# Kernel optimization log

Measured on AMD Instinct MI355X. Metric: run time of the kernel, lower is better.

Reference implementation:

```python
"""Hybrid autoregressive decoder trunk (DEPTH layers).

Each layer (pre-RMSNorm before every sub-layer, plain residual adds):
  1. h += 1/2 * SwiGLU_1(norm(h))                        (macaron first half-step)
  2. h += W_out [ S5-SSM group | Diff-attention group ]   (parallel head groups reading one
     normalised input through ONE combined input projection; outputs concatenated)
  3. h += CrossAttn(norm(h), norm(mem))                   (4 heads into 256 memory tokens)
  4. h += 1/2 * SwiGLU_2(norm(h))                        (macaron second half-step)
final RMSNorm.

Inputs: x (BATCH, SEQ, D_MODEL), mem (BATCH, MEM_LEN, D_MODEL), per-layer parameters stacked
along a leading DEPTH axis, one T5 relative-bias table (NUM_BUCKETS, DIFF_HEADS) shared by all layers.
Output: (BATCH, SEQ, D_MODEL).
"""
import math
import jax, jax.numpy as jnp
from jax import lax


D_MODEL = 1024
BATCH = 4
SEQ = 8192
DEPTH = 2

MEM_LEN = 256
SSM_WIDTH = D_MODEL // 2
SSM_GROUP = 16
SSM_GROUPS = SSM_WIDTH // SSM_GROUP
SSM_STATE = 64
DIFF_WIDTH = D_MODEL - SSM_WIDTH
DIFF_HEADS = 4
DIFF_V_DIM = DIFF_WIDTH // DIFF_HEADS
DIFF_QK_DIM = DIFF_V_DIM // 2
MIX_WIDTH = SSM_WIDTH + DIFF_WIDTH
IN_PROJ_WIDTH = SSM_WIDTH + 3 * DIFF_WIDTH
XATTN_HEADS = 4
XATTN_HEAD_DIM = D_MODEL // XATTN_HEADS
D_FF = ((8 * D_MODEL // 3 + 127) // 128) * 128
NUM_BUCKETS = 32
MAX_DISTANCE = 128
Q_BLOCK = 128
EPS = 1e-6


def rms_norm(x, gain):
    x32 = x.astype(jnp.float32)
    y = x32 * lax.rsqrt(jnp.mean(x32 * x32, axis=-1, keepdims=True) + EPS)
    return (y * gain.astype(jnp.float32)).astype(x.dtype)


def swiglu(x, w_gate, w_up, w_down):
    return (jax.nn.silu(x @ w_gate) * (x @ w_up)) @ w_down


def rel_bucket(rel):
    """T5 unidirectional bucket of distance rel = q_pos - k_pos (negative -> bucket 0, masked later)."""
    n = jnp.maximum(rel, 0)
    max_exact = NUM_BUCKETS // 2
    n_f = jnp.maximum(n, 1).astype(jnp.float32)
    large = max_exact + (jnp.log(n_f / max_exact) / math.log(MAX_DISTANCE / max_exact)
                         * (NUM_BUCKETS - max_exact)).astype(jnp.int32)
    large = jnp.minimum(large, NUM_BUCKETS - 1)
    return jnp.where(n < max_exact, n, large)


def s5_scan(u, lam_re, lam_im, b_re, b_im, c_re, c_im, d, log_dt):
    """u: (B, L, G, H) real. Complex diagonal state (G, P) per group, ZOH discretisation.
    Returns Re(C state) + D * u, shape (B, L, G, H), float32."""
    f32 = jnp.float32
    u32 = u.astype(f32)
    lam = lax.complex(jnp.minimum(lam_re.astype(f32), -1e-4), lam_im.astype(f32))
    dt = jnp.exp(log_dt.astype(f32))[:, None]
    lam_bar = jnp.exp(lam * dt)
    b = lax.complex(b_re.astype(f32), b_im.astype(f32))
    b_bar = ((lam_bar - 1.0) / lam)[:, :, None] * b
    bu = jnp.einsum('gph,blgh->blgp', b_bar, u32.astype(jnp.complex64))
    a = jnp.broadcast_to(lam_bar, (1, u.shape[1]) + lam_bar.shape)

    def combine(e_i, e_j):
        a_i, b_i = e_i
        a_j, b_j = e_j
        return a_j * a_i, a_j * b_i + b_j

    _, states = lax.associative_scan(combine, (a, bu), axis=1)
    c = lax.complex(c_re.astype(f32), c_im.astype(f32))
    return jnp.real(jnp.einsum('ghp,blgp->blgh', c, states)) + d.astype(f32) * u32


def diff_attention(q, k, v, lam, rel_bias):
    """Causal differential attention swept over 128-query blocks.
    q, k: (B, L, H, 2, dqk); v: (B, L, H, dv); lam scalar; rel_bias (NUM_BUCKETS, H)."""
    f32 = jnp.float32
    B, L = q.shape[0], q.shape[1]
    nb = L // Q_BLOCK
    scale = DIFF_QK_DIM ** -0.5
    k32 = k.astype(f32)
    v32 = v.astype(f32)
    q_blocks = q.astype(f32).reshape(B, nb, Q_BLOCK, DIFF_HEADS, 2, DIFF_QK_DIM).transpose(1, 0, 2, 3, 4, 5)
    starts = jnp.arange(nb, dtype=jnp.int32) * Q_BLOCK
    k_pos = jnp.arange(L, dtype=jnp.int32)
    table = rel_bias.astype(f32)

    def block(args):
        qb, start = args
        rel = (start + jnp.arange(Q_BLOCK, dtype=jnp.int32))[:, None] - k_pos[None, :]
        bias = table[rel_bucket(rel)].transpose(2, 0, 1)
        s = jnp.einsum('bqhmd,bkhmd->bhmqk', qb, k32) * scale + bias[None, :, None]
        s = jnp.where(rel >= 0, s, -jnp.inf)
        p = jax.nn.softmax(s, axis=-1)
        a = p[:, :, 0] - lam * p[:, :, 1]
        return jnp.einsum('bhqk,bkhe->bqhe', a, v32)

    out = lax.map(block, (q_blocks, starts))
    return out.transpose(1, 0, 2, 3, 4).reshape(B, L, DIFF_HEADS, DIFF_V_DIM)


def hybrid_mixer(u, w_in, lam_re, lam_im, b_re, b_im, c_re, c_im, d, log_dt, w_glu, b_glu,
                 ssm_out_norm, lq1, lk1, lq2, lk2, subln, w_out, rel_bias, lam_init):
    f32 = jnp.float32
    B, L, _ = u.shape
    z = u @ w_in
    o0 = SSM_WIDTH
    ssm_in = z[..., :o0].reshape(B, L, SSM_GROUPS, SSM_GROUP)
    q = z[..., o0:o0 + DIFF_WIDTH].reshape(B, L, DIFF_HEADS, 2, DIFF_QK_DIM)
    k = z[..., o0 + DIFF_WIDTH:o0 + 2 * DIFF_WIDTH].reshape(B, L, DIFF_HEADS, 2, DIFF_QK_DIM)
    v = z[..., o0 + 2 * DIFF_WIDTH:].reshape(B, L, DIFF_HEADS, DIFF_V_DIM)

    y = s5_scan(ssm_in, lam_re, lam_im, b_re, b_im, c_re, c_im, d, log_dt).reshape(B, L, SSM_WIDTH)
    y = jax.nn.gelu(y).astype(u.dtype) @ w_glu + b_glu
    y_val, y_gate = jnp.split(y, 2, axis=-1)
    y_ssm = rms_norm(y_val * jax.nn.sigmoid(y_gate), ssm_out_norm)

    lam = (jnp.exp(jnp.sum(lq1.astype(f32) * lk1.astype(f32)))
           - jnp.exp(jnp.sum(lq2.astype(f32) * lk2.astype(f32))) + lam_init)
    o = diff_attention(q, k, v, lam, rel_bias)
    o = rms_norm(o, subln) * (1.0 - lam_init)
    y_attn = o.reshape(B, L, DIFF_WIDTH).astype(u.dtype)

    return jnp.concatenate([y_ssm.astype(u.dtype), y_attn], axis=-1) @ w_out


def memory_cross_attention(hq, m, wq, wkv, wo):
    f32 = jnp.float32
    B, L, _ = hq.shape
    q = (hq @ wq).reshape(B, L, XATTN_HEADS, XATTN_HEAD_DIM)
    kv = (m @ wkv).reshape(B, m.shape[1], 2, XATTN_HEADS, XATTN_HEAD_DIM)
    s = jnp.einsum('bqhd,bkhd->bhqk', q.astype(f32), kv[:, :, 0].astype(f32)) * XATTN_HEAD_DIM ** -0.5
    p = jax.nn.softmax(s, axis=-1)
    o = jnp.einsum('bhqk,bkhd->bqhd', p, kv[:, :, 1].astype(f32)).astype(hq.dtype)
    return o.reshape(B, L, D_MODEL) @ wo


def setup_inputs(seed: int = 0) -> dict:
    key = jax.random.key(seed)
    ks = jax.random.split(key, 40)
    f32 = jnp.float32

    def nrm(k, shape, scale):
        return jax.random.normal(k, shape, f32) * scale

    def gain(k, shape):
        return 1.0 + 0.01 * jax.random.normal(k, shape, f32)

    Lr, D, F, G, P, H = DEPTH, D_MODEL, D_FF, SSM_GROUPS, SSM_STATE, SSM_GROUP
    lam_im0 = jnp.broadcast_to(math.pi * jnp.arange(P, dtype=f32), (Lr, G, P))
    return {
        "x": nrm(ks[0], (BATCH, SEQ, D), 1.0),
        "mem": nrm(ks[1], (BATCH, MEM_LEN, D), 1.0),
        "rel_bias": nrm(ks[2], (NUM_BUCKETS, DIFF_HEADS), 0.5),
        "ffn1_norm": gain(ks[3], (Lr, D)),
        "ffn1_w_gate": nrm(ks[4], (Lr, D, F), D ** -0.5),
        "ffn1_w_up": nrm(ks[5], (Lr, D, F), D ** -0.5),
        "ffn1_w_down": nrm(ks[6], (Lr, F, D), F ** -0.5),
        "mix_norm": gain(ks[7], (Lr, D)),
        "w_in": nrm(ks[8], (Lr, D, IN_PROJ_WIDTH), D ** -0.5),
        "ssm_lambda_re": -0.5 + 0.01 * jax.random.normal(ks[9], (Lr, G, P), f32),
        "ssm_lambda_im": lam_im0 + 0.01 * jax.random.normal(ks[10], (Lr, G, P), f32),
        "ssm_b_re": nrm(ks[11], (Lr, G, P, H), (2.0 * H) ** -0.5),
        "ssm_b_im": nrm(ks[12], (Lr, G, P, H), (2.0 * H) ** -0.5),
        "ssm_c_re": nrm(ks[13], (Lr, G, H, P), (2.0 * P) ** -0.5),
        "ssm_c_im": nrm(ks[14], (Lr, G, H, P), (2.0 * P) ** -0.5),
        "ssm_d": nrm(ks[15], (Lr, G, H), 1.0),
        "ssm_log_dt": jax.random.uniform(ks[16], (Lr, G), f32, math.log(1e-3), math.log(1e-1)),
        "ssm_w_glu": nrm(ks[17], (Lr, SSM_WIDTH, 2 * SSM_WIDTH), SSM_WIDTH ** -0.5),
        "ssm_b_glu": nrm(ks[18], (Lr, 2 * SSM_WIDTH), 0.01),
        "ssm_out_norm": gain(ks[19], (Lr, SSM_WIDTH)),
        "diff_lambda_q1": nrm(ks[20], (Lr, DIFF_QK_DIM), 0.1),
        "diff_lambda_k1": nrm(ks[21], (Lr, DIFF_QK_DIM), 0.1),
        "diff_lambda_q2": nrm(ks[22], (Lr, DIFF_QK_DIM), 0.1),
        "diff_lambda_k2": nrm(ks[23], (Lr, DIFF_QK_DIM), 0.1),
        "diff_subln": gain(ks[24], (Lr, DIFF_V_DIM)),
        "w_out": nrm(ks[25], (Lr, MIX_WIDTH, D), MIX_WIDTH ** -0.5),
        "xattn_norm": gain(ks[26], (Lr, D)),
        "mem_norm": gain(ks[27], (Lr, D)),
        "xattn_wq": nrm(ks[28], (Lr, D, D), D ** -0.5),
        "xattn_wkv": nrm(ks[29], (Lr, D, 2 * D), D ** -0.5),
        "xattn_wo": nrm(ks[30], (Lr, D, D), D ** -0.5),
        "ffn2_norm": gain(ks[31], (Lr, D)),
        "ffn2_w_gate": nrm(ks[32], (Lr, D, F), D ** -0.5),
        "ffn2_w_up": nrm(ks[33], (Lr, D, F), D ** -0.5),
        "ffn2_w_down": nrm(ks[34], (Lr, F, D), F ** -0.5),
        "final_norm": gain(ks[35], (D,)),
    }


def reference(x, mem, rel_bias, ffn1_norm, ffn1_w_gate, ffn1_w_up, ffn1_w_down, mix_norm, w_in,
              ssm_lambda_re, ssm_lambda_im, ssm_b_re, ssm_b_im, ssm_c_re, ssm_c_im, ssm_d,
              ssm_log_dt, ssm_w_glu, ssm_b_glu, ssm_out_norm, diff_lambda_q1, diff_lambda_k1,
              diff_lambda_q2, diff_lambda_k2, diff_subln, w_out, xattn_norm, mem_norm, xattn_wq,
              xattn_wkv, xattn_wo, ffn2_norm, ffn2_w_gate, ffn2_w_up, ffn2_w_down, final_norm):
    h = x
    for l in range(DEPTH):
        lam_init = 0.8 - 0.6 * math.exp(-0.3 * l)
        h = h + 0.5 * swiglu(rms_norm(h, ffn1_norm[l]), ffn1_w_gate[l], ffn1_w_up[l], ffn1_w_down[l])
        h = h + hybrid_mixer(rms_norm(h, mix_norm[l]), w_in[l], ssm_lambda_re[l], ssm_lambda_im[l],
                             ssm_b_re[l], ssm_b_im[l], ssm_c_re[l], ssm_c_im[l], ssm_d[l],
                             ssm_log_dt[l], ssm_w_glu[l], ssm_b_glu[l], ssm_out_norm[l],
                             diff_lambda_q1[l], diff_lambda_k1[l], diff_lambda_q2[l],
                             diff_lambda_k2[l], diff_subln[l], w_out[l], rel_bias, lam_init)
        h = h + memory_cross_attention(rms_norm(h, xattn_norm[l]), rms_norm(mem, mem_norm[l]),
                                       xattn_wq[l], xattn_wkv[l], xattn_wo[l])
        h = h + 0.5 * swiglu(rms_norm(h, ffn2_norm[l]), ffn2_w_gate[l], ffn2_w_up[l], ffn2_w_down[l])
    return rms_norm(h, final_norm)
```

## Files before the change

kernel.hip:

```cpp
#include <hip/hip_runtime.h>
#include <hip/hip_cooperative_groups.h>
#include <cstdio>
#include <cstdint>
namespace cg = cooperative_groups;

#define LAS __attribute__((address_space(3)))
typedef unsigned short bf16_t;
typedef short bf16x8 __attribute__((ext_vector_type(8)));
typedef float f32x4 __attribute__((ext_vector_type(4)));
typedef float f32x2 __attribute__((ext_vector_type(2)));
typedef unsigned u32x4 __attribute__((ext_vector_type(4)));
typedef unsigned u32x2 __attribute__((ext_vector_type(2)));
typedef __bf16 bf16x2_t __attribute__((ext_vector_type(2)));

#ifndef PROBE
#define PROBE 0
#endif
#ifndef DEBUG_CHECK
#define DEBUG_CHECK 0
#endif

constexpr int D = 1024, BATCH = 4, SEQ = 8192, T = BATCH * SEQ, DEPTH = 2, MEM = 256, FF = 2816;
constexpr int SSMW = 512, NG = 32, NP = 64, CH = 32  , NCH = SEQ / CH  , UPW = 640  ;
constexpr float EPS = 1e-6f, LOG2E = 1.4426950408889634f;
// ... 19 lines not shown
constexpr int LDS_RED = 131072; constexpr int LDS_XB = 131072 + 8192;

struct Args { const float* in[36]; float* out; unsigned char* ws; };
typedef const __attribute__((address_space(4))) Args* KArgsP;
#define KARGS() ({ KArgsP _p = (KArgsP)__builtin_amdgcn_kernarg_segment_ptr(); asm volatile("" : "+s"(_p)); _p; })

__device__ __forceinline__ unsigned cvtpk(float lo, float hi) { f32x2 v = {lo, hi}; bf16x2_t b = __builtin_convertvector(v, bf16x2_t); return __builtin_bit_cast(unsigned, b); }
__device__ __forceinline__ float bf2f(bf16_t x) { return __uint_as_float((unsigned)x << 16); }
__device__ __forceinline__ float wave_sum(float v) {
#pragma unroll
    for (int o = 1; o < 64; o <<= 1) v += __shfl_xor(v, o);
    return v;
}
__device__ __forceinline__ float fq_sum(float v) { v += __shfl_xor(v, 16); v += __shfl_xor(v, 32); return v; }
__device__ __forceinline__ float max3f(float a, float b, float c) { float r; asm("v_max3_f32 %0, %1, %2, %3" : "=v"(r) : "v"(a), "v"(b), "v"(c)); return r; }
__device__ __forceinline__ float xl_max(float v) {
    u32x2 r = __builtin_amdgcn_permlane32_swap(__float_as_uint(v), __float_as_uint(v), false, false); v = fmaxf(__uint_as_float(r[0]), __uint_as_float(r[1]));
    r = __builtin_amdgcn_permlane16_swap(__float_as_uint(v), __float_as_uint(v), false, false); return fmaxf(__uint_as_float(r[0]), __uint_as_float(r[1]));
}
__device__ __forceinline__ float fq_max(float v) { v = fmaxf(v, __shfl_xor(v, 16)); v = fmaxf(v, __shfl_xor(v, 32)); return v; }
__device__ __forceinline__ u32x4 pack8(f32x4 a, f32x4 b) { u32x4 w; w.x = cvtpk(a[0], a[1]); w.y = cvtpk(a[2], a[3]); w.z = cvtpk(b[0], b[1]); w.w = cvtpk(b[2], b[3]); return w; }
__device__ __forceinline__ float fast_exp2(float x) { return __builtin_amdgcn_exp2f(x); }
__device__ __forceinline__ float fast_rcp(float x) { return __builtin_amdgcn_rcpf(x); }
__device__ __forceinline__ float sigmoidf_(float x) { return fast_rcp(1.f + fast_exp2(-x * LOG2E)); }


__device__ __forceinline__ float ss_sum16(const float* ss16, int row) {
    const f32x4* p = (const f32x4*)(ss16 + (size_t)row * 16); const f32x4 a = p[0], b = p[1], c = p[2], d = p[3];
    return (((a[0] + a[1]) + (a[2] + a[3])) + ((b[0] + b[1]) + (b[2] + b[3]))) + (((c[0] + c[1]) + (c[2] + c[3])) + ((d[0] + d[1]) + (d[2] + d[3])));
}
#define XB_TMO      128
#define XB_XCNT(j)  (256  + 64 * (j))
#define XB_XSUB(j)  (1280 + 64 * (j))
// ... 475 lines not shown
                xr = nr; xi = ni;
            }
        }
        __syncthreads();
    }
};

struct GainSpec { const float* g1; const float* g2; float g2s; };
__device__ __forceinline__ float gain_of(const GainSpec& gs, int k) {
    if (!gs.g1) return 1.f;
    if (gs.g2 && k >= 512) return gs.g2[(k - 512) & 127] * gs.g2s;
    return gs.g1[k];
}
__device__ __forceinline__ void transpose_item(const float* W, int K, int N, bf16_t* WT, bool il, int nh, int hb, const GainSpec gs, LAS float* scr, int item, int lane) {
    const int nblk = N / 32, kb = item / nblk, nb = item % nblk, k0 = 64 * kb, n0 = 32 * nb;
#pragma unroll 8
    for (int i = 0; i < 32; ++i) { const int kk = 2 * i + (lane >> 5); scr[kk * 33 + (lane & 31)] = W[(size_t)(k0 + kk) * N + n0 + (lane & 31)] * gain_of(gs, k0 + kk); }
    asm volatile("s_waitcnt lgkmcnt(0)" ::: "memory");
    const int c = lane & 7;
#pragma unroll
    for (int j = 0; j < 4; ++j) { const int n = (lane >> 3) + 8 * j; const LAS float* s = scr + (8 * c) * 33 + n;
        u32x4 o; o.x = cvtpk(s[0 * 33], s[1 * 33]); o.y = cvtpk(s[2 * 33], s[3 * 33]); o.z = cvtpk(s[4 * 33], s[5 * 33]); o.w = cvtpk(s[6 * 33], s[7 * 33]);
        int row = n0 + n; if (il) { const int jj = row % nh, half = hb + row / nh; row = (jj >> 7) * 256 + half * 128 + (jj & 127); }
        *(u32x4*)(WT + (size_t)row * K + k0 + 8 * c) = o; }
    asm volatile("s_waitcnt lgkmcnt(0)" ::: "memory");
}

__device__ __forceinline__ void ssm_matrices(KArgsP a, int l, int g, LAS unsigned char* lds, bf16_t* Bm, bf16_t* Mt) {
    int tid = threadIdx.x; asm volatile("" : "+v"(tid));
    LAS f32x2* lamtab = (LAS f32x2*)lds;
    LAS f32x2* cc = (LAS f32x2*)(lds + 16896);
    LAS f32x2* bb = (LAS f32x2*)(lds + 16896 + 8192);
// ... 49 lines not shown
    int tid = threadIdx.x; asm volatile("" : "+v"(tid));
    const int lane = tid & 63, wave = tid >> 6, bid = blockIdx.x;
    for (int it = bid; it < DEPTH * NG; it += G) { const int l = it >> 5, g = it & 31;
        ssm_matrices(a, l, g, lds, (bf16_t*)(ws + WS_W + l * W_LAYER + W_BM) + (size_t)g * 256 * 512, (bf16_t*)(ws + WS_W + l * W_LAYER + W_MT) + (size_t)g * 512 * UPW); }
    if (bid == 0) {
        float* sm = (float*)(ws + WS_SMALL);
        if (tid < 128) { const int l = tid >> 6, i = tid & 63;
            const float d1 = wave_sum(a->in[20][l * 64 + i] * a->in[21][l * 64 + i]), d2 = wave_sum(a->in[22][l * 64 + i] * a->in[23][l * 64 + i]);
            if (i == 0) sm[l] = expf(d1) - expf(d2) + (0.8f - 0.6f * expf(-0.3f * (float)l)); }
        for (int idx = tid; idx < 4 * 132; idx += 512) { const int h = idx / 132, n = idx % 132; int bk;
            if (n < 16) bk = n; else { const float nf = (float)n; int lg = 16 + (int)(logf(nf / 16.f) / 2.0794415416798357f * 16.f); bk = lg < 31 ? lg : 31; }
            sm[16 + idx] = a->in[2][bk * 4 + h] * LOG2E; }
    }
    { LAS float* scr = (LAS float*)(lds + wave * 16384);
      const int gw = bid * 8 + wave, NGW = G * 8;
      for (int it = gw; it < DEPTH * 12288; it += NGW) {
          const int l = it / 12288; int r = it % 12288; unsigned char* wl = ws + WS_W + l * W_LAYER;
          const GainSpec none{nullptr, nullptr, 0.f};
          if (r < 1408) { transpose_item(a->in[4] + (size_t)l * D * FF, D, FF, (bf16_t*)(wl + W_GU1), true, FF, 0, GainSpec{a->in[3] + l * D, nullptr, 0.f}, scr, r, lane); continue; } r -= 1408;
          if (r < 1408) { transpose_item(a->in[5] + (size_t)l * D * FF, D, FF, (bf16_t*)(wl + W_GU1), true, FF, 1, GainSpec{a->in[3] + l * D, nullptr, 0.f}, scr, r, lane); continue; } r -= 1408;
          if (r < 1408) { transpose_item(a->in[6] + (size_t)l * FF * D, FF, D, (bf16_t*)(wl + W_D1), false, 1, 0, none, scr, r, lane); continue; } r -= 1408;
          if (r < 1408) { transpose_item(a->in[32] + (size_t)l * D * FF, D, FF, (bf16_t*)(wl + W_GU2), true, FF, 0, GainSpec{a->in[31] + l * D, nullptr, 0.f}, scr, r, lane); continue; } r -= 1408;
          if (r < 1408) { transpose_item(a->in[33] + (size_t)l * D * FF, D, FF, (bf16_t*)(wl + W_GU2), true, FF, 1, GainSpec{a->in[31] + l * D, nullptr, 0.f}, scr, r, lane); continue; } r -= 1408;
          if (r < 1408) { transpose_item(a->in[34] + (size_t)l * FF * D, FF, D, (bf16_t*)(wl + W_D2), false, 1, 0, none, scr, r, lane); continue; } r -= 1408;
          if (r < 1024) { transpose_item(a->in[8] + (size_t)l * D * 2048, D, 2048, (bf16_t*)(wl + W_IN), false, 1, 0, GainSpec{a->in[7] + l * D, nullptr, 0.f}, scr, r, lane); continue; } r -= 1024;
          if (r < 256) { transpose_item(a->in[17] + (size_t)l * 512 * 1024, 512, 1024, (bf16_t*)(wl + W_GLU), true, 512, 0, none, scr, r, lane); continue; } r -= 256;
          if (r < 512) { transpose_item(a->in[25] + (size_t)l * D * D, D, D, (bf16_t*)(wl + W_OUT), false, 1, 0, GainSpec{a->in[19] + l * 512, a->in[24] + l * 128, 1.f - (0.8f - 0.6f * expf(-0.3f * (float)l))}, scr, r, lane); continue; } r -= 512;
          if (r < 512) { transpose_item(a->in[28] + (size_t)l * D * D, D, D, (bf16_t*)(wl + W_Q), false, 1, 0, GainSpec{a->in[26] + l * D, nullptr, 0.f}, scr, r, lane); continue; } r -= 512;
          if (r < 1024) { transpose_item(a->in[29] + (size_t)l * D * 2048, D, 2048, (bf16_t*)(wl + W_KV), false, 1, 0, none, scr, r, lane); continue; } r -= 1024;
          transpose_item(a->in[30] + (size_t)l * D * D, D, D, (bf16_t*)(wl + W_O), false, 1, 0, none, scr, r, lane);
      }
// ... 5 lines not shown
          for (int j = 0; j < 4; ++j) { v[j] = *((const f32x4*)src + lane + 64 * j); s += (v[j][0] * v[j][0] + v[j][1] * v[j][1]) + (v[j][2] * v[j][2] + v[j][3] * v[j][3]); }
          s = wave_sum(s);
          if (!ismem) { if (lane < 16) ((float*)(ws + WS_SS))[(size_t)row * 16 + lane] = lane == 0 ? s : 0.f;
#pragma unroll
              for (int j = 0; j < 4; ++j) *((u32x2*)(ws + WS_HB + (size_t)row * D * 2) + lane + 64 * j) = (u32x2){cvtpk(v[j][0], v[j][1]), cvtpk(v[j][2], v[j][3])};
          } else { const float rs = rsqrtf(s * (1.f / D) + EPS); const float* gn = a->in[27] + l * D;
#pragma unroll
              for (int j = 0; j < 4; ++j) { const f32x4 gg = *((const f32x4*)gn + lane + 64 * j);
                  *((u32x2*)(ws + WS_MEMN + ((size_t)l * 1024 + mrow) * D * 2) + lane + 64 * j) = (u32x2){cvtpk(v[j][0] * rs * gg[0], v[j][1] * rs * gg[1]), cvtpk(v[j][2] * rs * gg[2], v[j][3] * rs * gg[3])}; }
          }
      }
    }
}

constexpr int AT_KROW = 256, AT_VROW = 128, AT_KBUF = 64 * AT_KROW, AT_VBUF = 128 * AT_VROW;
constexpr int AT_K0 = 0, AT_V0 = 2 * AT_KBUF, AT_BIAS = AT_V0 + 2 * AT_VBUF;

__device__ __forceinline__ void attn_qblock(int b, int h, int q0, float lam, LAS unsigned char* lds, const bf16_t* qbuf, const bf16_t* kbuf, const bf16_t* vT, bf16_t* mix, const float* bias_g) {
    int tid = threadIdx.x; asm volatile("" : "+v"(tid));
    const int lane = tid & 63, w = __builtin_amdgcn_readfirstlane(tid >> 6), r = lane & 15, g = lane >> 4;
    const int qw0 = q0 + w * 16, qrow = qw0 + r;
    LAS float* biasl = (LAS float*)(lds + AT_BIAS);
    if (tid < 129) biasl[tid] = bias_g[h * 132 + tid];
    bf16x8 qf[2][2];
    { const bf16_t* qp = qbuf + ((size_t)(b * SEQ + qrow)) * 512 + h * 128 + g * 8;
#pragma unroll
      for (int m = 0; m < 2; ++m)
#pragma unroll
          for (int ks = 0; ks < 2; ++ks) qf[m][ks] = *(const bf16x8*)(qp + m * 64 + ks * 32); }
    f32x4 o[2][8];
#pragma unroll
    for (int m = 0; m < 2; ++m)
#pragma unroll
        for (int db = 0; db < 8; ++db) o[m][db] = (f32x4){0.f, 0.f, 0.f, 0.f};
    float mrow[2] = {-INFINITY, -INFINITY}, lrow[2] = {0.f, 0.f};
    const int ntiles = (q0 + 128) >> 6;
    unsigned gk[2], lk[2], gv[2], lv[2];
#pragma unroll
    for (int i = 0; i < 2; ++i) { const int c = tid + i * 512;
        { const int key = c >> 4, ch = c & 15, rho = ((key >> 5) * 2 + ((key >> 2) & 1)) * 16 + ((key >> 3) & 3) * 4 + (key & 3); gk[i] = key * 512 + ch * 8; lk[i] = rho * AT_KROW + ((ch ^ (rho & 15)) * 16); }
        { const int dv = c >> 3, ch = c & 7; gv[i] = dv * SEQ + ch * 8; lv[i] = dv * AT_VROW + ((ch ^ ((dv >> 1) & 7)) * 16); } }
    const bf16_t* kbase = kbuf + ((size_t)b * SEQ) * 512 + h * 128;
    const bf16_t* vbase = vT + ((size_t)(b * 4 + h) * 128) * SEQ;
    u32x4 kreg[2], vreg[2];
#pragma unroll
    for (int i = 0; i < 2; ++i) { kreg[i] = *(const u32x4*)(kbase + gk[i]); vreg[i] = *(const u32x4*)(vbase + gv[i]); }
#pragma unroll
    for (int i = 0; i < 2; ++i) { *(LAS u32x4*)(lds + AT_K0 + lk[i]) = kreg[i]; *(LAS u32x4*)(lds + AT_V0 + lv[i]) = vreg[i]; }
    __syncthreads();
    const float cfar = biasl[128];
    for (int kt = 0; kt < ntiles; ++kt) {
        const int cur = kt & 1, k0 = kt * 64;
        const bool pf = (kt + 1 < ntiles);
        if (pf) {
#pragma unroll
            for (int i = 0; i < 2; ++i) { kreg[i] = *(const u32x4*)(kbase + (size_t)(k0 + 64) * 512 + gk[i]); vreg[i] = *(const u32x4*)(vbase + (k0 + 64) + gv[i]); } }
        if (k0 <= qw0 + 15) {
            LAS unsigned char* Kb = lds + AT_K0 + cur * AT_KBUF; LAS unsigned char* Vb = lds + AT_V0 + cur * AT_VBUF;
            f32x4 s[2][4];
            bf16x8 kfa[8], kfb[8];
#pragma unroll
            for (int kb = 0; kb < 4; ++kb)
#pragma unroll
                for (int ks = 0; ks < 2; ++ks) kfa[kb * 2 + ks] = *(const LAS bf16x8*)(Kb + (kb * 16 + r) * AT_KROW + (((ks * 4 + g) ^ r) * 16));
            __builtin_amdgcn_sched_barrier(0);
#pragma unroll
            for (int kb = 0; kb < 4; ++kb)
#pragma unroll
                for (int ks = 0; ks < 2; ++ks) kfb[kb * 2 + ks] = *(const LAS bf16x8*)(Kb + (kb * 16 + r) * AT_KROW + (((8 + ks * 4 + g) ^ r) * 16));
            __builtin_amdgcn_sched_barrier(0);
            __builtin_amdgcn_s_setprio(1);
#pragma unroll
            for (int kb = 0; kb < 4; ++kb) { s[0][kb] = __builtin_amdgcn_mfma_f32_16x16x32_bf16(kfa[kb * 2], qf[0][0], (f32x4){0.f, 0.f, 0.f, 0.f}, 0, 0, 0);
                s[0][kb] = __builtin_amdgcn_mfma_f32_16x16x32_bf16(kfa[kb * 2 + 1], qf[0][1], s[0][kb], 0, 0, 0); }
            __builtin_amdgcn_sched_barrier(0);
            bf16x8 vfa[8];
#pragma unroll
            for (int db = 0; db < 4; ++db)
#pragma unroll
                for (int kk = 0; kk < 2; ++kk) vfa[db * 2 + kk] = *(const LAS bf16x8*)(Vb + (db * 16 + r) * AT_VROW + (((kk * 4 + g) ^ (r >> 1)) * 16));
            __builtin_amdgcn_sched_barrier(0);
#pragma unroll
            for (int kb = 0; kb < 4; ++kb) { s[1][kb] = __builtin_amdgcn_mfma_f32_16x16x32_bf16(kfb[kb * 2], qf[1][0], (f32x4){0.f, 0.f, 0.f, 0.f}, 0, 0, 0);
                s[1][kb] = __builtin_amdgcn_mfma_f32_16x16x32_bf16(kfb[kb * 2 + 1], qf[1][1], s[1][kb], 0, 0, 0); }
            __builtin_amdgcn_s_setprio(0);
            __builtin_amdgcn_sched_barrier(0);
            const bool far = (qw0 - (k0 + 63)) >= 128;
            float cf = cfar;
            if (!far) { cf = 0.f;
                float badd[4][4];
#pragma unroll
                for (int kb = 0; kb < 4; ++kb)
#pragma unroll
                    for (int j = 0; j < 4; ++j) { const int key = k0 + (kb >> 1) * 32 + g * 8 + (kb & 1) * 4 + j, dist = qrow - key;
                        const int idx = dist < 0 ? 0 : (dist > 128 ? 128 : dist);
                        badd[kb][j] = biasl[idx]; }
#pragma unroll
                for (int kb = 0; kb < 4; ++kb)
#pragma unroll
                    for (int j = 0; j < 4; ++j) { const int key = k0 + (kb >> 1) * 32 + g * 8 + (kb & 1) * 4 + j;
                        const float ad = (qrow >= key) ? badd[kb][j] : -INFINITY;
                        s[0][kb][j] += ad; s[1][kb][j] += ad; }
            }
            bf16x8 pfr[2][2];
#pragma unroll
            for (int m = 0; m < 2; ++m) {
                float mx = max3f(s[m][0][0], s[m][0][1], s[m][0][2]);
                mx = max3f(mx, s[m][0][3], s[m][1][0]); mx = max3f(mx, s[m][1][1], s[m][1][2]); mx = max3f(mx, s[m][1][3], s[m][2][0]);
                mx = max3f(mx, s[m][2][1], s[m][2][2]); mx = max3f(mx, s[m][2][3], s[m][3][0]); mx = max3f(mx, s[m][3][1], s[m][3][2]); mx = fmaxf(mx, s[m][3][3]);
                mx = xl_max(mx) + cf;
                if (__any((mx - mrow[m]) > 6.0f)) {
                    const float mnew = fmaxf(mrow[m], mx), alpha = fast_exp2(mrow[m] - mnew);
                    mrow[m] = mnew; lrow[m] *= alpha;
#pragma unroll
                    for (int db = 0; db < 8; ++db) o[m][db] = o[m][db] * alpha;
                }
                const float mc = mrow[m] - cf;
                f32x2 ps2 = {0.f, 0.f};
#pragma unroll
                for (int kb = 0; kb < 4; ++kb) {
                    f32x2 a = {s[m][kb][0], s[m][kb][1]}, c = {s[m][kb][2], s[m][kb][3]};
                    a = a - mc; c = c - mc;
                    a[0] = fast_exp2(a[0]); a[1] = fast_exp2(a[1]); c[0] = fast_exp2(c[0]); c[1] = fast_exp2(c[1]);
                    ps2 = ps2 + a; ps2 = ps2 + c;
                    s[m][kb][0] = a[0]; s[m][kb][1] = a[1]; s[m][kb][2] = c[0]; s[m][kb][3] = c[1];
                }
                lrow[m] += ps2[0] + ps2[1];
#pragma unroll
                for (int kk = 0; kk < 2; ++kk) { const u32x4 pw = pack8(s[m][2 * kk], s[m][2 * kk + 1]); pfr[m][kk] = __builtin_bit_cast(bf16x8, pw); }
            }
            __builtin_amdgcn_sched_barrier(0);
            bf16x8 vfb[8];
#pragma unroll
            for (int db = 0; db < 4; ++db)
#pragma unroll
                for (int kk = 0; kk < 2; ++kk) vfb[db * 2 + kk] = *(const LAS bf16x8*)(Vb + ((db + 4) * 16 + r) * AT_VROW + (((kk * 4 + g) ^ (r >> 1)) * 16));
            __builtin_amdgcn_sched_barrier(0);
            __builtin_amdgcn_s_setprio(1);
#pragma unroll
            for (int db = 0; db < 4; ++db)
#pragma unroll
                for (int kk = 0; kk < 2; ++kk) {
                    o[0][db] = __builtin_amdgcn_mfma_f32_16x16x32_bf16(vfa[db * 2 + kk], pfr[0][kk], o[0][db], 0, 0, 0);
                    o[1][db] = __builtin_amdgcn_mfma_f32_16x16x32_bf16(vfa[db * 2 + kk], pfr[1][kk], o[1][db], 0, 0, 0); }
            __builtin_amdgcn_sched_barrier(0);
#pragma unroll
            for (int db = 0; db < 4; ++db)
#pragma unroll
                for (int kk = 0; kk < 2; ++kk) {
                    o[0][db + 4] = __builtin_amdgcn_mfma_f32_16x16x32_bf16(vfb[db * 2 + kk], pfr[0][kk], o[0][db + 4], 0, 0, 0);
                    o[1][db + 4] = __builtin_amdgcn_mfma_f32_16x16x32_bf16(vfb[db * 2 + kk], pfr[1][kk], o[1][db + 4], 0, 0, 0); }
            __builtin_amdgcn_s_setprio(0);
        }
        if (pf) {
#pragma unroll
            for (int i = 0; i < 2; ++i) { *(LAS u32x4*)(lds + AT_K0 + (cur ^ 1) * AT_KBUF + lk[i]) = kreg[i]; *(LAS u32x4*)(lds + AT_V0 + (cur ^ 1) * AT_VBUF + lv[i]) = vreg[i]; } }
        __syncthreads();
    }
    const float inv0 = 1.f / fq_sum(lrow[0]), inv1 = lam / fq_sum(lrow[1]);
    float ssq = 0.f;
#pragma unroll
    for (int db = 0; db < 8; ++db)
#pragma unroll
        for (int j = 0; j < 4; ++j) { const float v = o[0][db][j] * inv0 - o[1][db][j] * inv1; o[0][db][j] = v; ssq += v * v; }
    ssq = fq_sum(ssq);
    const float rn = rsqrtf(ssq * (1.f / 128.f) + EPS);
    bf16_t* op = mix + ((size_t)(b * SEQ + qrow)) * D + 512 + h * 128 + g * 4;
#pragma unroll
    for (int db = 0; db < 8; ++db) *(u32x2*)(op + db * 16) = (u32x2){cvtpk(o[0][db][0] * rn, o[0][db][1] * rn), cvtpk(o[0][db][2] * rn, o[0][db][3] * rn)};
}

#if DEBUG_CHECK
__device__ __forceinline__ unsigned hash_u(unsigned x) { x ^= x >> 16; x *= 0x7feb352dU; x ^= x >> 15; x *= 0x846ca68bU; x ^= x >> 16; return x; }
__device__ __forceinline__ void dbg_flag(unsigned* ctl, int id, float got, float ref, float rtol, float atol) {
// ... 37 lines not shown
        if ((int)blockIdx.x < 128) { PH Ssm1Sched S{bid}; EpiSsm1 E{(bf16_t*)(ar + AR_UP), ka->in[9] + (size_t)l * NG * NP, ka->in[10] + (size_t)l * NG * NP, ka->in[16] + (size_t)l * NG};
          gemm_phase<EpiSsm1, Ssm1Sched, false>(lds, (const bf16_t*)(ar + AR_UP), (const bf16_t*)(wl + W_BM), UPW, 512, 512, S, E); }
        else if (l == 0) { PH WkvSched S{G, bid}; EpiWkv E{(bf16_t*)(ws + WS_KX), (bf16_t*)(ws + WS_VXT)};
          gemm_phase<EpiWkv, WkvSched, false>(lds, (const bf16_t*)(ws + WS_MEMN), (const bf16_t*)(ws + WS_W + W_KV), D, D, D, S, E); }
        GSYNC();
        for (int rep = 0; rep < (PROBE == 3 ? 2 : 1); ++rep)
        { PH Ssm2Sched S{G, bid}; EpiSsm2 E{(bf16_t*)(ar + AR_Y)};
          gemm_phase<EpiSsm2, Ssm2Sched, false>(lds, (const bf16_t*)(ar + AR_UP), (const bf16_t*)(wl + W_MT), UPW, UPW, UPW, S, E); }
        GSYNC();
        for (int rep = 0; rep < (PROBE == 8 ? 2 : 1); ++rep)
        { PH StdSched S; S.init(T, 1024, G, bid, 512, 512); EpiGlu E{(bf16_t*)(ar + AR_MIX), ka->in[18] + (size_t)l * 1024, ssm_ss + (size_t)l * T * 16};
          gemm_phase<EpiGlu, StdSched, true>(lds, (const bf16_t*)(ar + AR_Y), (const bf16_t*)(wl + W_GLU), 512, 512, 512, S, E); }
        GSYNC();
        { PH const float lam = smalls[l];
          for (int rep = 0; rep < (PROBE == 1 ? 2 : 1); ++rep)
          for (int uidx = bid; uidx < 512; uidx += G) { const int bh = uidx >> 5, j = uidx & 31, b = bh >> 2, h = bh & 3;
              attn_qblock(b, h, j * 128, lam, lds, (const bf16_t*)(ar + AR_Q), (const bf16_t*)(ar + AR_K), (const bf16_t*)(ar + AR_VT), (bf16_t*)(ar + AR_MIX), smalls + 16);
              attn_qblock(b, h, (63 - j) * 128, lam, lds, (const bf16_t*)(ar + AR_Q), (const bf16_t*)(ar + AR_K), (const bf16_t*)(ar + AR_VT), (bf16_t*)(ar + AR_MIX), smalls + 16); }
          bf16_t* mix = (bf16_t*)(ar + AR_MIX); const float* sq = ssm_ss + (size_t)l * T * 16;
          for (int row = bid * 8 + wave; row < T; row += G * 8) { const float rs = rsqrtf(ss_sum16(sq, row) * (1.f / 512.f) + EPS);
              u32x4* p = (u32x4*)(mix + (size_t)row * D) + lane; u32x4 v = *p;
              v.x = cvtpk(__uint_as_float(v.x << 16) * rs, __uint_as_float(v.x & 0xffff0000u) * rs); v.y = cvtpk(__uint_as_float(v.y << 16) * rs, __uint_as_float(v.y & 0xffff0000u) * rs);
              v.z = cvtpk(__uint_as_float(v.z << 16) * rs, __uint_as_float(v.z & 0xffff0000u) * rs); v.w = cvtpk(__uint_as_float(v.w << 16) * rs, __uint_as_float(v.w & 0xffff0000u) * rs);
              *p = v; } }
        GSYNC();
        for (int rep = (PROBE == 7 ? 0 : 1); rep < 2; ++rep)
        { PH StdSched S; S.init(T, D, G, bid, D, D); EpiResid E{hb, ssb + (size_t)(4 * l + 2) * T * 16, (PROBE == 7 && rep == 0) ? 0.f : 1.f};
          gemm_phase<EpiResid, StdSched, true>(lds, (const bf16_t*)(ar + AR_MIX), (const bf16_t*)(wl + W_OUT), D, D, D, S, E); }
        GSYNC();
        for (int rep = 0; rep < (PROBE == 3 ? 2 : 1); ++rep)
        { PH StdSched S; S.init(T, D, G, bid, D, D); EpiWq E{(bf16_t*)(ar + AR_QX), ssb + (size_t)(4 * l + 2) * T * 16, 0.0625f * LOG2E};
// ... 58 lines not shown
```

Baseline: 4.807 ms.

## Restructure diff-attention loop with triple-buffered KV and staggered PV across wave groups

```diff
diff --git a/kernel.hip b/kernel.hip
--- a/kernel.hip
+++ b/kernel.hip
@@ -57,9 +57,10 @@
 }
 __device__ __forceinline__ float fq_sum(float v) { v += __shfl_xor(v, 16); v += __shfl_xor(v, 32); return v; }
 __device__ __forceinline__ float max3f(float a, float b, float c) { float r; asm("v_max3_f32 %0, %1, %2, %3" : "=v"(r) : "v"(a), "v"(b), "v"(c)); return r; }
+__device__ __forceinline__ float max2f(float a, float b) { float r; asm("v_max_f32_e32 %0, %1, %2" : "=v"(r) : "v"(a), "v"(b)); return r; }
 __device__ __forceinline__ float xl_max(float v) {
-    u32x2 r = __builtin_amdgcn_permlane32_swap(__float_as_uint(v), __float_as_uint(v), false, false); v = fmaxf(__uint_as_float(r[0]), __uint_as_float(r[1]));
-    r = __builtin_amdgcn_permlane16_swap(__float_as_uint(v), __float_as_uint(v), false, false); return fmaxf(__uint_as_float(r[0]), __uint_as_float(r[1]));
+    u32x2 r = __builtin_amdgcn_permlane32_swap(__float_as_uint(v), __float_as_uint(v), false, false); v = max2f(__uint_as_float(r[0]), __uint_as_float(r[1]));
+    r = __builtin_amdgcn_permlane16_swap(__float_as_uint(v), __float_as_uint(v), false, false); return max2f(__uint_as_float(r[0]), __uint_as_float(r[1]));
 }
 __device__ __forceinline__ float fq_max(float v) { v = fmaxf(v, __shfl_xor(v, 16)); v = fmaxf(v, __shfl_xor(v, 32)); return v; }
 __device__ __forceinline__ u32x4 pack8(f32x4 a, f32x4 b) { u32x4 w; w.x = cvtpk(a[0], a[1]); w.y = cvtpk(a[2], a[3]); w.z = cvtpk(b[0], b[1]); w.w = cvtpk(b[2], b[3]); return w; }
@@ -565,8 +566,11 @@
 }
 __device__ __forceinline__ void transpose_item(const float* W, int K, int N, bf16_t* WT, bool il, int nh, int hb, const GainSpec gs, LAS float* scr, int item, int lane) {
     const int nblk = N / 32, kb = item / nblk, nb = item % nblk, k0 = 64 * kb, n0 = 32 * nb;
-#pragma unroll 8
-    for (int i = 0; i < 32; ++i) { const int kk = 2 * i + (lane >> 5); scr[kk * 33 + (lane & 31)] = W[(size_t)(k0 + kk) * N + n0 + (lane & 31)] * gain_of(gs, k0 + kk); }
+    float tv[32];
+#pragma unroll
+    for (int i = 0; i < 32; ++i) { const int kk = 2 * i + (lane >> 5); tv[i] = W[(size_t)(k0 + kk) * N + n0 + (lane & 31)]; }
+#pragma unroll
+    for (int i = 0; i < 32; ++i) { const int kk = 2 * i + (lane >> 5); scr[kk * 33 + (lane & 31)] = tv[i] * gain_of(gs, k0 + kk); }
     asm volatile("s_waitcnt lgkmcnt(0)" ::: "memory");
     const int c = lane & 7;
 #pragma unroll
@@ -646,7 +650,8 @@
     }
     { LAS float* scr = (LAS float*)(lds + wave * 16384);
       const int gw = bid * 8 + wave, NGW = G * 8;
-      for (int it = gw; it < DEPTH * 12288; it += NGW) {
+      const int nssm = (G > DEPTH * NG) ? DEPTH * NG : 0;
+      for (int it = (bid - nssm) * 8 + wave; bid >= nssm && it < DEPTH * 12288; it += (G - nssm) * 8) {
           const int l = it / 12288; int r = it % 12288; unsigned char* wl = ws + WS_W + l * W_LAYER;
           const GainSpec none{nullptr, nullptr, 0.f};
           if (r < 1408) { transpose_item(a->in[4] + (size_t)l * D * FF, D, FF, (bf16_t*)(wl + W_GU1), true, FF, 0, GainSpec{a->in[3] + l * D, nullptr, 0.f}, scr, r, lane); continue; } r -= 1408;
@@ -682,13 +687,119 @@
 }
 
 constexpr int AT_KROW = 256, AT_VROW = 128, AT_KBUF = 64 * AT_KROW, AT_VBUF = 128 * AT_VROW;
-constexpr int AT_K0 = 0, AT_V0 = 2 * AT_KBUF, AT_BIAS = AT_V0 + 2 * AT_VBUF;
+constexpr int AT_NBUF = 3, AT_K0 = 0, AT_V0 = AT_NBUF * AT_KBUF, AT_BIAS = AT_V0 + AT_NBUF * AT_VBUF;
+
+__device__ __forceinline__ void at_pv(LAS unsigned char* Vb, int r, int g, const bf16x8 (&pfr)[2][2], f32x4 (&o)[2][8], f32x4 (&ol)[2]) {
+    bf16x8 vfa[8], vfb[8];
+#pragma unroll
+    for (int db = 0; db < 4; ++db)
+#pragma unroll
+        for (int kk = 0; kk < 2; ++kk) vfa[db * 2 + kk] = *(const LAS bf16x8*)(Vb + (db * 16 + r) * AT_VROW + (((kk * 4 + g) ^ (r >> 1)) * 16));
+    __builtin_amdgcn_sched_barrier(0);
+#pragma unroll
+    for (int db = 0; db < 4; ++db)
+#pragma unroll
+        for (int kk = 0; kk < 2; ++kk) vfb[db * 2 + kk] = *(const LAS bf16x8*)(Vb + ((db + 4) * 16 + r) * AT_VROW + (((kk * 4 + g) ^ (r >> 1)) * 16));
+    __builtin_amdgcn_sched_barrier(0);
+    __builtin_amdgcn_s_setprio(1);
+#pragma unroll
+    for (int kk = 0; kk < 2; ++kk) {
+#pragma unroll
+        for (int db = 0; db < 4; ++db) {
+            o[0][db] = __builtin_amdgcn_mfma_f32_16x16x32_bf16(vfa[db * 2 + kk], pfr[0][kk], o[0][db], 0, 0, 0);
+            o[1][db] = __builtin_amdgcn_mfma_f32_16x16x32_bf16(vfa[db * 2 + kk], pfr[1][kk], o[1][db], 0, 0, 0); }
+        __builtin_amdgcn_sched_barrier(0); }
+#pragma unroll
+    for (int kk = 0; kk < 2; ++kk) {
+#pragma unroll
+        for (int db = 0; db < 4; ++db) {
+            o[0][db + 4] = __builtin_amdgcn_mfma_f32_16x16x32_bf16(vfb[db * 2 + kk], pfr[0][kk], o[0][db + 4], 0, 0, 0);
+            o[1][db + 4] = __builtin_amdgcn_mfma_f32_16x16x32_bf16(vfb[db * 2 + kk], pfr[1][kk], o[1][db + 4], 0, 0, 0); }
+        __builtin_amdgcn_sched_barrier(0); }
+    { const short one = (short)0x3F80; const bf16x8 ones = {one, one, one, one, one, one, one, one};
+#pragma unroll
+      for (int kk = 0; kk < 2; ++kk) { ol[0] = __builtin_amdgcn_mfma_f32_16x16x32_bf16(ones, pfr[0][kk], ol[0], 0, 0, 0); ol[1] = __builtin_amdgcn_mfma_f32_16x16x32_bf16(ones, pfr[1][kk], ol[1], 0, 0, 0); } }
+    __builtin_amdgcn_s_setprio(0);
+    __builtin_amdgcn_sched_barrier(0);
+}
+
+__device__ __forceinline__ void at_qk_sm(LAS unsigned char* Kb, const LAS float* biasl, int r, int g, int k0, int qw0, int qrow, float cfar,
+                                         const bf16x8 (&qf)[2][2], float (&mrow)[2], f32x4 (&ol)[2], f32x4 (&o)[2][8], bf16x8 (&pfr)[2][2], bool first) {
+    f32x4 s[2][4];
+    const bool far = (qw0 - (k0 + 63)) >= 128;
+    const float cf = far ? cfar : 0.f;
+    const float ci0 = first ? cf : cf - mrow[0], ci1 = first ? cf : cf - mrow[1];
+    bf16x8 kfa[8], kfb[8];
+#pragma unroll
+    for (int kb = 0; kb < 4; ++kb)
+#pragma unroll
+        for (int ks = 0; ks < 2; ++ks) kfa[kb * 2 + ks] = *(const LAS bf16x8*)(Kb + (kb * 16 + r) * AT_KROW + (((ks * 4 + g) ^ r) * 16));
+    __builtin_amdgcn_sched_barrier(0);
+#pragma unroll
+    for (int kb = 0; kb < 4; ++kb)
+#pragma unroll
+        for (int ks = 0; ks < 2; ++ks) kfb[kb * 2 + ks] = *(const LAS bf16x8*)(Kb + (kb * 16 + r) * AT_KROW + (((8 + ks * 4 + g) ^ r) * 16));
+    __builtin_amdgcn_sched_barrier(0);
+    __builtin_amdgcn_s_setprio(1);
+#pragma unroll
+    for (int kb = 0; kb < 4; ++kb) s[0][kb] = __builtin_amdgcn_mfma_f32_16x16x32_bf16(kfa[kb * 2], qf[0][0], (f32x4){ci0, ci0, ci0, ci0}, 0, 0, 0);
+    __builtin_amdgcn_sched_barrier(0);
+#pragma unroll
+    for (int kb = 0; kb < 4; ++kb) s[0][kb] = __builtin_amdgcn_mfma_f32_16x16x32_bf16(kfa[kb * 2 + 1], qf[0][1], s[0][kb], 0, 0, 0);
+    __builtin_amdgcn_sched_barrier(0);
+#pragma unroll
+    for (int kb = 0; kb < 4; ++kb) s[1][kb] = __builtin_amdgcn_mfma_f32_16x16x32_bf16(kfb[kb * 2], qf[1][0], (f32x4){ci1, ci1, ci1, ci1}, 0, 0, 0);
+    __builtin_amdgcn_sched_barrier(0);
+#pragma unroll
+    for (int kb = 0; kb < 4; ++kb) s[1][kb] = __builtin_amdgcn_mfma_f32_16x16x32_bf16(kfb[kb * 2 + 1], qf[1][1], s[1][kb], 0, 0, 0);
+    __builtin_amdgcn_s_setprio(0);
+    __builtin_amdgcn_sched_barrier(0);
+    if (!far) {
+        float badd[4][4];
+#pragma unroll
+        for (int kb = 0; kb < 4; ++kb)
+#pragma unroll
+            for (int j = 0; j < 4; ++j) { const int key = k0 + (kb >> 1) * 32 + g * 8 + (kb & 1) * 4 + j, dist = qrow - key;
+                const int idx = dist < 0 ? 0 : (dist > 128 ? 128 : dist);
+                badd[kb][j] = biasl[idx]; }
+#pragma unroll
+        for (int kb = 0; kb < 4; ++kb)
+#pragma unroll
+            for (int j = 0; j < 4; ++j) { const int key = k0 + (kb >> 1) * 32 + g * 8 + (kb & 1) * 4 + j;
+                const float ad = (qrow >= key) ? badd[kb][j] : -INFINITY;
+                s[0][kb][j] += ad; s[1][kb][j] += ad; }
+    }
+#pragma unroll
+    for (int m = 0; m < 2; ++m) {
+        float mx = max3f(s[m][0][0], s[m][0][1], s[m][0][2]);
+        mx = max3f(mx, s[m][0][3], s[m][1][0]); mx = max3f(mx, s[m][1][1], s[m][1][2]); mx = max3f(mx, s[m][1][3], s[m][2][0]);
+        mx = max3f(mx, s[m][2][1], s[m][2][2]); mx = max3f(mx, s[m][2][3], s[m][3][0]); mx = max3f(mx, s[m][3][1], s[m][3][2]); mx = max2f(mx, s[m][3][3]);
+        mx = xl_max(mx);
+        if (first || __any(mx > 6.0f)) {
+            const float delta = first ? mx : fmaxf(mx, 0.f), alpha = first ? 0.f : fast_exp2(-delta);
+            mrow[m] = first ? delta : mrow[m] + delta;
+            ol[m] = ol[m] * alpha;
+#pragma unroll
+            for (int db = 0; db < 8; ++db) o[m][db] = o[m][db] * alpha;
+#pragma unroll
+            for (int kb = 0; kb < 4; ++kb) s[m][kb] = s[m][kb] - delta;
+        }
+#pragma unroll
+        for (int kb = 0; kb < 4; ++kb)
+#pragma unroll
+            for (int j = 0; j < 4; ++j) s[m][kb][j] = fast_exp2(s[m][kb][j]);
+#pragma unroll
+        for (int kk = 0; kk < 2; ++kk) { const u32x4 pw = pack8(s[m][2 * kk], s[m][2 * kk + 1]); pfr[m][kk] = __builtin_bit_cast(bf16x8, pw); }
+    }
+}
 
 __device__ __forceinline__ void attn_qblock(int b, int h, int q0, float lam, LAS unsigned char* lds, const bf16_t* qbuf, const bf16_t* kbuf, const bf16_t* vT, bf16_t* mix, const float* bias_g) {
     int tid = threadIdx.x; asm volatile("" : "+v"(tid));
     const int lane = tid & 63, w = __builtin_amdgcn_readfirstlane(tid >> 6), r = lane & 15, g = lane >> 4;
+    const bool grpB = w >= 4;
     const int qw0 = q0 + w * 16, qrow = qw0 + r;
     LAS float* biasl = (LAS float*)(lds + AT_BIAS);
+    __syncthreads();
     if (tid < 129) biasl[tid] = bias_g[h * 132 + tid];
     bf16x8 qf[2][2];
     { const bf16_t* qp = qbuf + ((size_t)(b * SEQ + qrow)) * 512 + h * 128 + g * 8;
@@ -701,7 +812,13 @@
     for (int m = 0; m < 2; ++m)
 #pragma unroll
         for (int db = 0; db < 8; ++db) o[m][db] = (f32x4){0.f, 0.f, 0.f, 0.f};
-    float mrow[2] = {-INFINITY, -INFINITY}, lrow[2] = {0.f, 0.f};
+    float mrow[2] = {0.f, 0.f};
+    f32x4 ol[2] = {(f32x4){0.f, 0.f, 0.f, 0.f}, (f32x4){0.f, 0.f, 0.f, 0.f}};
+    bf16x8 pfr[2][2];
+#pragma unroll
+    for (int m = 0; m < 2; ++m)
+#pragma unroll
+        for (int kk = 0; kk < 2; ++kk) pfr[m][kk] = (bf16x8){0, 0, 0, 0, 0, 0, 0, 0};
     const int ntiles = (q0 + 128) >> 6;
     unsigned gk[2], lk[2], gv[2], lv[2];
 #pragma unroll
@@ -717,115 +834,26 @@
     for (int i = 0; i < 2; ++i) { *(LAS u32x4*)(lds + AT_K0 + lk[i]) = kreg[i]; *(LAS u32x4*)(lds + AT_V0 + lv[i]) = vreg[i]; }
     __syncthreads();
     const float cfar = biasl[128];
+    int cur = 0; bool pend = false;
     for (int kt = 0; kt < ntiles; ++kt) {
-        const int cur = kt & 1, k0 = kt * 64;
+        const int k0 = kt * 64, nxt = (cur == AT_NBUF - 1) ? 0 : cur + 1, prv = (cur == 0) ? AT_NBUF - 1 : cur - 1;
         const bool pf = (kt + 1 < ntiles);
         if (pf) {
 #pragma unroll
             for (int i = 0; i < 2; ++i) { kreg[i] = *(const u32x4*)(kbase + (size_t)(k0 + 64) * 512 + gk[i]); vreg[i] = *(const u32x4*)(vbase + (k0 + 64) + gv[i]); } }
-        if (k0 <= qw0 + 15) {
-            LAS unsigned char* Kb = lds + AT_K0 + cur * AT_KBUF; LAS unsigned char* Vb = lds + AT_V0 + cur * AT_VBUF;
-            f32x4 s[2][4];
-            bf16x8 kfa[8], kfb[8];
-#pragma unroll
-            for (int kb = 0; kb < 4; ++kb)
-#pragma unroll
-                for (int ks = 0; ks < 2; ++ks) kfa[kb * 2 + ks] = *(const LAS bf16x8*)(Kb + (kb * 16 + r) * AT_KROW + (((ks * 4 + g) ^ r) * 16));
-            __builtin_amdgcn_sched_barrier(0);
-#pragma unroll
-            for (int kb = 0; kb < 4; ++kb)
-#pragma unroll
-                for (int ks = 0; ks < 2; ++ks) kfb[kb * 2 + ks] = *(const LAS bf16x8*)(Kb + (kb * 16 + r) * AT_KROW + (((8 + ks * 4 + g) ^ r) * 16));
-            __builtin_amdgcn_sched_barrier(0);
-            __builtin_amdgcn_s_setprio(1);
-#pragma unroll
-            for (int kb = 0; kb < 4; ++kb) { s[0][kb] = __builtin_amdgcn_mfma_f32_16x16x32_bf16(kfa[kb * 2], qf[0][0], (f32x4){0.f, 0.f, 0.f, 0.f}, 0, 0, 0);
-                s[0][kb] = __builtin_amdgcn_mfma_f32_16x16x32_bf16(kfa[kb * 2 + 1], qf[0][1], s[0][kb], 0, 0, 0); }
-            __builtin_amdgcn_sched_barrier(0);
-            bf16x8 vfa[8];
-#pragma unroll
-            for (int db = 0; db < 4; ++db)
-#pragma unroll
-                for (int kk = 0; kk < 2; ++kk) vfa[db * 2 + kk] = *(const LAS bf16x8*)(Vb + (db * 16 + r) * AT_VROW + (((kk * 4 + g) ^ (r >> 1)) * 16));
-            __builtin_amdgcn_sched_barrier(0);
-#pragma unroll
-            for (int kb = 0; kb < 4; ++kb) { s[1][kb] = __builtin_amdgcn_mfma_f32_16x16x32_bf16(kfb[kb * 2], qf[1][0], (f32x4){0.f, 0.f, 0.f, 0.f}, 0, 0, 0);
-                s[1][kb] = __builtin_amdgcn_mfma_f32_16x16x32_bf16(kfb[kb * 2 + 1], qf[1][1], s[1][kb], 0, 0, 0); }
-            __builtin_amdgcn_s_setprio(0);
-            __builtin_amdgcn_sched_barrier(0);
-            const bool far = (qw0 - (k0 + 63)) >= 128;
-            float cf = cfar;
-            if (!far) { cf = 0.f;
-                float badd[4][4];
-#pragma unroll
-                for (int kb = 0; kb < 4; ++kb)
-#pragma unroll
-                    for (int j = 0; j < 4; ++j) { const int key = k0 + (kb >> 1) * 32 + g * 8 + (kb & 1) * 4 + j, dist = qrow - key;
-                        const int idx = dist < 0 ? 0 : (dist > 128 ? 128 : dist);
-                        badd[kb][j] = biasl[idx]; }
-#pragma unroll
-                for (int kb = 0; kb < 4; ++kb)
-#pragma unroll
-                    for (int j = 0; j < 4; ++j) { const int key = k0 + (kb >> 1) * 32 + g * 8 + (kb & 1) * 4 + j;
-                        const float ad = (qrow >= key) ? badd[kb][j] : -INFINITY;
-                        s[0][kb][j] += ad; s[1][kb][j] += ad; }
-            }
-            bf16x8 pfr[2][2];
-#pragma unroll
-            for (int m = 0; m < 2; ++m) {
-                float mx = max3f(s[m][0][0], s[m][0][1], s[m][0][2]);
-                mx = max3f(mx, s[m][0][3], s[m][1][0]); mx = max3f(mx, s[m][1][1], s[m][1][2]); mx = max3f(mx, s[m][1][3], s[m][2][0]);
-                mx = max3f(mx, s[m][2][1], s[m][2][2]); mx = max3f(mx, s[m][2][3], s[m][3][0]); mx = max3f(mx, s[m][3][1], s[m][3][2]); mx = fmaxf(mx, s[m][3][3]);
-                mx = xl_max(mx) + cf;
-                if (__any((mx - mrow[m]) > 6.0f)) {
-                    const float mnew = fmaxf(mrow[m], mx), alpha = fast_exp2(mrow[m] - mnew);
-                    mrow[m] = mnew; lrow[m] *= alpha;
-#pragma unroll
-                    for (int db = 0; db < 8; ++db) o[m][db] = o[m][db] * alpha;
-                }
-                const float mc = mrow[m] - cf;
-                f32x2 ps2 = {0.f, 0.f};
-#pragma unroll
-                for (int kb = 0; kb < 4; ++kb) {
-                    f32x2 a = {s[m][kb][0], s[m][kb][1]}, c = {s[m][kb][2], s[m][kb][3]};
-                    a = a - mc; c = c - mc;
-                    a[0] = fast_exp2(a[0]); a[1] = fast_exp2(a[1]); c[0] = fast_exp2(c[0]); c[1] = fast_exp2(c[1]);
-                    ps2 = ps2 + a; ps2 = ps2 + c;
-                    s[m][kb][0] = a[0]; s[m][kb][1] = a[1]; s[m][kb][2] = c[0]; s[m][kb][3] = c[1];
-                }
-                lrow[m] += ps2[0] + ps2[1];
-#pragma unroll
-                for (int kk = 0; kk < 2; ++kk) { const u32x4 pw = pack8(s[m][2 * kk], s[m][2 * kk + 1]); pfr[m][kk] = __builtin_bit_cast(bf16x8, pw); }
-            }
-            __builtin_amdgcn_sched_barrier(0);
-            bf16x8 vfb[8];
-#pragma unroll
-            for (int db = 0; db < 4; ++db)
-#pragma unroll
-                for (int kk = 0; kk < 2; ++kk) vfb[db * 2 + kk] = *(const LAS bf16x8*)(Vb + ((db + 4) * 16 + r) * AT_VROW + (((kk * 4 + g) ^ (r >> 1)) * 16));
-            __builtin_amdgcn_sched_barrier(0);
-            __builtin_amdgcn_s_setprio(1);
-#pragma unroll
-            for (int db = 0; db < 4; ++db)
-#pragma unroll
-                for (int kk = 0; kk < 2; ++kk) {
-                    o[0][db] = __builtin_amdgcn_mfma_f32_16x16x32_bf16(vfa[db * 2 + kk], pfr[0][kk], o[0][db], 0, 0, 0);
-                    o[1][db] = __builtin_amdgcn_mfma_f32_16x16x32_bf16(vfa[db * 2 + kk], pfr[1][kk], o[1][db], 0, 0, 0); }
-            __builtin_amdgcn_sched_barrier(0);
-#pragma unroll
-            for (int db = 0; db < 4; ++db)
-#pragma unroll
-                for (int kk = 0; kk < 2; ++kk) {
-                    o[0][db + 4] = __builtin_amdgcn_mfma_f32_16x16x32_bf16(vfb[db * 2 + kk], pfr[0][kk], o[0][db + 4], 0, 0, 0);
-                    o[1][db + 4] = __builtin_amdgcn_mfma_f32_16x16x32_bf16(vfb[db * 2 + kk], pfr[1][kk], o[1][db + 4], 0, 0, 0); }
-            __builtin_amdgcn_s_setprio(0);
-        }
+        const bool active = (k0 <= qw0 + 15);
+        if (grpB && pend) at_pv(lds + AT_V0 + prv * AT_VBUF, r, g, pfr, o, ol);
+        if (active) at_qk_sm(lds + AT_K0 + cur * AT_KBUF, biasl, r, g, k0, qw0, qrow, cfar, qf, mrow, ol, o, pfr, kt == 0);
+        if (!grpB && active) at_pv(lds + AT_V0 + cur * AT_VBUF, r, g, pfr, o, ol);
+        pend = active;
         if (pf) {
 #pragma unroll
-            for (int i = 0; i < 2; ++i) { *(LAS u32x4*)(lds + AT_K0 + (cur ^ 1) * AT_KBUF + lk[i]) = kreg[i]; *(LAS u32x4*)(lds + AT_V0 + (cur ^ 1) * AT_VBUF + lv[i]) = vreg[i]; } }
+            for (int i = 0; i < 2; ++i) { *(LAS u32x4*)(lds + AT_K0 + nxt * AT_KBUF + lk[i]) = kreg[i]; *(LAS u32x4*)(lds + AT_V0 + nxt * AT_VBUF + lv[i]) = vreg[i]; } }
         __syncthreads();
-    }
-    const float inv0 = 1.f / fq_sum(lrow[0]), inv1 = lam / fq_sum(lrow[1]);
+        cur = nxt;
+    }
+    if (grpB && pend) { const int prv = (cur == 0) ? AT_NBUF - 1 : cur - 1; at_pv(lds + AT_V0 + prv * AT_VBUF, r, g, pfr, o, ol); }
+    const float inv0 = 1.f / ol[0][0], inv1 = lam / ol[1][0];
     float ssq = 0.f;
 #pragma unroll
     for (int db = 0; db < 8; ++db)
@@ -893,7 +921,10 @@
         GSYNC();
         { PH const float lam = smalls[l];
           for (int rep = 0; rep < (PROBE == 1 ? 2 : 1); ++rep)
-          for (int uidx = bid; uidx < 512; uidx += G) { const int bh = uidx >> 5, j = uidx & 31, b = bh >> 2, h = bh & 3;
+          for (int uidx = bid; uidx < 512; uidx += G) {
+              int bh = uidx >> 5, j = uidx & 31;
+              if (G == 256) { bh = (bid & 7) + 8 * (uidx >> 8); j = bid >> 3; }
+              const int b = bh >> 2, h = bh & 3;
               attn_qblock(b, h, j * 128, lam, lds, (const bf16_t*)(ar + AR_Q), (const bf16_t*)(ar + AR_K), (const bf16_t*)(ar + AR_VT), (bf16_t*)(ar + AR_MIX), smalls + 16);
               attn_qblock(b, h, (63 - j) * 128, lam, lds, (const bf16_t*)(ar + AR_Q), (const bf16_t*)(ar + AR_K), (const bf16_t*)(ar + AR_VT), (bf16_t*)(ar + AR_MIX), smalls + 16); }
           bf16_t* mix = (bf16_t*)(ar + AR_MIX); const float* sq = ssm_ss + (size_t)l * T * 16;
```

After: 4.635 ms. 3.6% less time.
